# Optimization experiments

Hardware: AMD Instinct MI355X
Metric: run time of the kernel (lower is better)

## Reference

```python
"""Hybrid autoregressive decoder layer (Hymba-style parallel head groups).

Per layer: macaron half-step SwiGLU FFN -> parallel token mixer -> macaron half-step SwiGLU FFN.
Every sub-layer uses pre-RMSNorm, adaLN shift/scale/gate from the conditioning vector c, and a
plain residual add. The token mixer uses one combined input projection whose columns are split
into two head groups: (A) stick-breaking attention heads and (B) LongNet dilated sliding-window
attention heads with a shared T5 relative-position bias. Each group output is RMS-normalised
per head, the groups are concatenated, and one output projection maps back to D_MODEL.
A final RMSNorm is applied.

Inputs: x (BATCH, SEQ, D_MODEL) float32, c (BATCH, D_MODEL) float32, plus parameters.
Output: (BATCH, SEQ, D_MODEL).
"""
import math
import jax
import jax.numpy as jnp
from jax import lax
import numpy as np

D_MODEL = 1024
BATCH = 16
SEQ = 2048
DEPTH = 1

HEAD_DIM = 64
N_HEADS_SB = 8
N_HEADS_DIL = 8
D_SB = N_HEADS_SB * HEAD_DIM
D_DIL = N_HEADS_DIL * HEAD_DIM
D_MIX = D_SB + D_DIL
D_FF = 2816
DIL_CONFIGS = ((128, 1), (512, 4), (2048, 16))
BLOCK = 128
N_BUCKETS = 32
MAX_DISTANCE = 2048
N_MOD = 9
EPS = 1e-6
NEG_INF = -1e30


def rmsnorm(x, g):
    x32 = x.astype(jnp.float32)
    y = x32 * lax.rsqrt(jnp.mean(x32 * x32, axis=-1, keepdims=True) + EPS)
    return y.astype(x.dtype) * g


def modulate(x, g, shift, scale):
    return rmsnorm(x, g) * (1 + scale[:, None, :]) + shift[:, None, :]


def swiglu(h, w_gate, w_up, w_down):
    return (jax.nn.silu(h @ w_gate) * (h @ w_up)) @ w_down


def to_heads(a, n_heads):
    b, s, _ = a.shape
    return a.reshape(b, s, n_heads, HEAD_DIM).transpose(0, 2, 1, 3)


def from_heads(a):
    b, h, s, d = a.shape
    return a.transpose(0, 2, 1, 3).reshape(b, s, h * d)


def t5_causal_bucket(n):
    max_exact = N_BUCKETS // 2
    nf = np.maximum(n, 1).astype(np.float32)
    large = max_exact + (np.log(nf / max_exact) / math.log(MAX_DISTANCE / max_exact)
                         * (N_BUCKETS - max_exact)).astype(np.int32)
    large = np.minimum(large, N_BUCKETS - 1)
    return np.where(n < max_exact, n, large).astype(np.int32)


def stick_breaking_attention(q, k, v):
    b, h, s, dh = q.shape
    n_blk = s // BLOCK
    scale = dh ** -0.5
    key_pos = jnp.arange(s)

    def one_block(blk):
        qb = lax.dynamic_slice_in_dim(q, blk * BLOCK, BLOCK, axis=2)
        z = jnp.einsum('bhtd,bhsd->bhts', qb, k).astype(jnp.float32) * scale
        q_pos = blk * BLOCK + jnp.arange(BLOCK)
        causal = key_pos[None, :] < q_pos[:, None]
        log_not = jnp.where(causal, jax.nn.log_sigmoid(-z), 0.0)
        suffix = lax.cumsum(log_not, axis=3, reverse=True) - log_not
        w = jnp.where(causal, jnp.exp(jax.nn.log_sigmoid(z) + suffix), 0.0)
        return jnp.einsum('bhts,bhsd->bhtd', w.astype(v.dtype), v)

    out = lax.map(one_block, jnp.arange(n_blk))
    return out.transpose(1, 2, 0, 3, 4).reshape(b, h, s, dh)


def dilated_config(q, k, v, bias_table, window, dilation):
    b, h, s, dh = q.shape
    n_steps = window // dilation
    sub_len = s // dilation
    n_blk = -(-sub_len // BLOCK)
    pad = n_blk * BLOCK - sub_len

    def to_residue(a):
        a = a.reshape(b, h, sub_len, dilation, dh).transpose(0, 1, 3, 2, 4)
        a = jnp.pad(a, ((0, 0), (0, 0), (0, 0), (0, pad), (0, 0)))
        return a.reshape(b, h, dilation, n_blk, BLOCK, dh)

    def with_prev(a):
        prev = jnp.pad(a, ((0, 0), (0, 0), (0, 0), (1, 0), (0, 0), (0, 0)))[:, :, :, :-1]
        return jnp.concatenate([prev, a], axis=4)

    qr = to_residue(q)
    kb = with_prev(to_residue(k))
    vb = with_prev(to_residue(v))
    z = jnp.einsum('bhrnqd,bhrnkd->bhrnqk', qr, kb).astype(jnp.float32) * (dh ** -0.5)

    step = BLOCK + np.arange(BLOCK)[:, None] - np.arange(2 * BLOCK)[None, :]
    in_band = (step >= 0) & (step <= n_steps)
    has_prev = (np.arange(n_blk)[:, None, None] > 0) | (np.arange(2 * BLOCK)[None, None, :] >= BLOCK)
    valid = in_band[None] & has_prev

    bias = bias_table[t5_causal_bucket(np.arange(n_steps + 1) * dilation)]
    bias = bias[np.clip(step, 0, n_steps)].astype(jnp.float32)
    z = z + bias.transpose(2, 0, 1)[None, :, None, None]
    z = jnp.where(valid[None, None, None], z, NEG_INF)

    m = jnp.max(z, axis=-1, keepdims=True)
    e = jnp.exp(z - m)
    denom = jnp.sum(e, axis=-1)
    o = jnp.einsum('bhrnqk,bhrnkd->bhrnqd', e.astype(v.dtype), vb) / denom[..., None].astype(v.dtype)
    lse = m[..., 0] + jnp.log(denom)

    def from_residue(a):
        a = a.reshape(b, h, dilation, n_blk * BLOCK, a.shape[-1])[:, :, :, :sub_len]
        return a.transpose(0, 1, 3, 2, 4).reshape(b, h, s, a.shape[-1])

    return from_residue(o), from_residue(lse[..., None])[..., 0]


def dilated_attention(q, k, v, bias_table):
    outs, lses = [], []
    for window, dilation in DIL_CONFIGS:
        o, lse = dilated_config(q, k, v, bias_table, window, dilation)
        outs.append(o)
        lses.append(lse)
    alpha = jax.nn.softmax(jnp.stack(lses, axis=0), axis=0)
    return jnp.einsum('cbhs,cbhsd->bhsd', alpha.astype(q.dtype), jnp.stack(outs, axis=0))


def token_mixer(h, w_in, g_sb_out, g_dil_out, w_out, rel_bias):
    qkv = h @ w_in
    q_sb, k_sb, v_sb, q_dil, k_dil, v_dil = jnp.split(
        qkv, [D_SB, 2 * D_SB, 3 * D_SB, 3 * D_SB + D_DIL, 3 * D_SB + 2 * D_DIL], axis=-1)
    o_sb = stick_breaking_attention(to_heads(q_sb, N_HEADS_SB), to_heads(k_sb, N_HEADS_SB),
                                    to_heads(v_sb, N_HEADS_SB))
    o_dil = dilated_attention(to_heads(q_dil, N_HEADS_DIL), to_heads(k_dil, N_HEADS_DIL),
                              to_heads(v_dil, N_HEADS_DIL), rel_bias)
    o_sb = rmsnorm(o_sb, g_sb_out[:, None, :])
    o_dil = rmsnorm(o_dil, g_dil_out[:, None, :])
    o = jnp.concatenate([from_heads(o_sb), from_heads(o_dil)], axis=-1)
    return o @ w_out


def setup_inputs(seed: int = 0) -> dict:
    key = jax.random.key(seed)
    ks = jax.random.split(key, 20)
    f32 = jnp.float32

    def nrm(k, shape, scale):
        return jax.random.normal(k, shape, f32) * scale

    def gain(k, shape):
        return 1.0 + 0.05 * jax.random.normal(k, shape, f32)

    L, D = DEPTH, D_MODEL
    return {
        'x': nrm(ks[0], (BATCH, SEQ, D), 1.0),
        'c': nrm(ks[1], (BATCH, D), 1.0),
        'w_ada': nrm(ks[2], (L, D, N_MOD * D), 0.5 * D ** -0.5),
        'b_ada': nrm(ks[3], (L, N_MOD * D), 0.02),
        'g_ffn1': gain(ks[4], (L, D)),
        'w1_gate': nrm(ks[5], (L, D, D_FF), D ** -0.5),
        'w1_up': nrm(ks[6], (L, D, D_FF), D ** -0.5),
        'w1_down': nrm(ks[7], (L, D_FF, D), D_FF ** -0.5),
        'g_mix': gain(ks[8], (L, D)),
        'w_in': nrm(ks[9], (L, D, 3 * D_MIX), D ** -0.5),
        'g_sb_out': gain(ks[10], (L, N_HEADS_SB, HEAD_DIM)),
        'g_dil_out': gain(ks[11], (L, N_HEADS_DIL, HEAD_DIM)),
        'w_out': nrm(ks[12], (L, D_MIX, D), D_MIX ** -0.5),
        'rel_bias': nrm(ks[13], (N_BUCKETS, N_HEADS_DIL), 0.5),
        'g_ffn2': gain(ks[14], (L, D)),
        'w2_gate': nrm(ks[15], (L, D, D_FF), D ** -0.5),
        'w2_up': nrm(ks[16], (L, D, D_FF), D ** -0.5),
        'w2_down': nrm(ks[17], (L, D_FF, D), D_FF ** -0.5),
        'g_final': gain(ks[18], (D,)),
    }


def reference(x, c, w_ada, b_ada, g_ffn1, w1_gate, w1_up, w1_down, g_mix, w_in, g_sb_out,
              g_dil_out, w_out, rel_bias, g_ffn2, w2_gate, w2_up, w2_down, g_final):
    for l in range(DEPTH):
        mod = (jax.nn.silu(c) @ w_ada[l] + b_ada[l]).reshape(c.shape[0], N_MOD, D_MODEL)
        sh1, sc1, gt1, sh2, sc2, gt2, sh3, sc3, gt3 = [mod[:, i] for i in range(N_MOD)]
        h = modulate(x, g_ffn1[l], sh1, sc1)
        x = x + 0.5 * gt1[:, None, :] * swiglu(h, w1_gate[l], w1_up[l], w1_down[l])
        h = modulate(x, g_mix[l], sh2, sc2)
        x = x + gt2[:, None, :] * token_mixer(h, w_in[l], g_sb_out[l], g_dil_out[l], w_out[l], rel_bias)
        h = modulate(x, g_ffn2[l], sh3, sc3)
        x = x + 0.5 * gt3[:, None, :] * swiglu(h, w2_gate[l], w2_up[l], w2_down[l])
    return rmsnorm(x, g_final)
```

## Files before the change

### kernel.hip

```cpp
#include <hip/hip_runtime.h>
#include <cstdio>
#include <cstdint>
namespace pg8 {
#define PG8_LAS __attribute__((address_space(3)))
typedef unsigned short bf16_t;
typedef short bf16x8 __attribute__((ext_vector_type(8)));
typedef float f32x4 __attribute__((ext_vector_type(4)));
typedef unsigned u32x4 __attribute__((ext_vector_type(4)));
constexpr int BM = 256, BK = 64, HALF = 128, HTB = HALF * BK * 2  , STAGE_BYTES = 8 * HTB, NXCD = 8, WGM = 8;

__host__ __device__ __forceinline__ int lds_byte(int r, int c) { const int st = (r >> 4) * 2 + (c >> 5), rr = r & 15, cc = c & 31, ob = rr * 64 + cc * 2; return st * 1024 + (ob ^ (((ob >> 9) & 1) << 5)); }
__host__ __device__ __forceinline__ void stage_rc(int b, int& R, int& C) { const int st = b / 1024, sb = b % 1024, swz = sb ^ (((sb >> 9) & 1) << 5); R = (st >> 1) * 16 + swz / 64; C = (st & 1) * 32 + (swz % 64) / 2; }
__host__ __device__ __forceinline__ int perm32(int rho) { const int n = rho >> 4, i = rho & 15; return 8 * (i >> 2) + 4 * n + (i & 3); }

struct Unit { int pm, pn; };
struct Gemm { const bf16_t* A; const bf16_t* Bt; int M, N, K; };

struct StaticOrder {
    int nM, nN, nwg, G, c;
    __host__ __device__ void init(int M, int N, int G_, int c_) { nM = M / BM; nN = N / BM; nwg = nM * nN; G = G_; c = c_; }
    __host__ __device__ bool next(int i, Unit& u) const {
        const long L = (long)i * G + c; if (L >= nwg) return false;
        int wgid = (int)L; { const int q = nwg / NXCD, r = nwg % NXCD, xcd = wgid % NXCD, off = wgid / NXCD; wgid = (xcd < r ? xcd * (q + 1) : r * (q + 1) + (xcd - r) * q) + off; }
        const int nig = WGM * nN, gid = wgid / nig, fm = gid * WGM, gsz = (nM - fm) < WGM ? (nM - fm) : WGM;
// ... 11 lines not shown
__device__ __forceinline__ float silu1(float x) { return x * __builtin_amdgcn_rcpf(1.0f + __builtin_amdgcn_exp2f(-LOG2E * x)); }
__device__ __forceinline__ f32x4 silu4(f32x4 v) { f32x4 o; o.x = silu1(v.x); o.y = silu1(v.y); o.z = silu1(v.z); o.w = silu1(v.w); return o; }

struct EpiSwiGLU {
    static constexpr bool PERM = true, AFTER_DRAIN = false;
    bf16_t* H; const float* rowss; const float* bias;
    __device__ __forceinline__ void operator()(const f32x4 (&acc)[2][2][4][2], const Unit& u, int wr, int wc, int fr, int fq) const {
        const int row0 = u.pm * BM + wr * 64 + fr, b = u.pm >> 3;
        const int hc = u.pn * 128 + wc * 32 + 8 * fq;
        const float* bp = bias + (size_t)b * 5632 + u.pn * 256 + wc * 32 + 8 * fq;
        const f32x4 bg0 = *(const f32x4*)(bp), bg1 = *(const f32x4*)(bp + 4), bu0 = *(const f32x4*)(bp + 128), bu1 = *(const f32x4*)(bp + 132);
#pragma unroll
        for (int ai = 0; ai < 2; ++ai)
#pragma unroll
            for (int m = 0; m < 4; ++m) {
                const int r = row0 + ai * HALF + m * 16;
                const float rs = __builtin_amdgcn_rsqf(rowss[r] * (1.0f / 1024.0f) + RMS_EPS);
                const f32x4 g0 = acc[ai][0][m][0] * rs + bg0, g1 = acc[ai][0][m][1] * rs + bg1, u0 = acc[ai][1][m][0] * rs + bu0, u1 = acc[ai][1][m][1] * rs + bu1;
                const f32x4 h0 = silu4(g0) * u0, h1 = silu4(g1) * u1;
                u32x4 w; w.x = cvtpk(h0[0], h0[1]); w.y = cvtpk(h0[2], h0[3]); w.z = cvtpk(h1[0], h1[1]); w.w = cvtpk(h1[2], h1[3]);
                *(u32x4*)(H + (size_t)r * 2816 + hc) = w;
            }
    }
};
struct EpiQKV {
    static constexpr bool PERM = true, AFTER_DRAIN = false;
    bf16_t* O; const float* rowss; const float* bias;
    __device__ __forceinline__ void operator()(const f32x4 (&acc)[2][2][4][2], const Unit& u, int wr, int wc, int fr, int fq) const {
        const int row0 = u.pm * BM + wr * 64 + fr, b = u.pm >> 3;
        const int c0 = u.pn * BM + wc * 32 + 8 * fq;
        const float sc = (u.pn < 2 || u.pn == 6 || u.pn == 7) ? (0.125f * LOG2E) : 1.0f;
        const float* bp = bias + (size_t)b * 3072 + c0;
        f32x4 bv[2][2];
#pragma unroll
        for (int bj = 0; bj < 2; ++bj)
#pragma unroll
            for (int n = 0; n < 2; ++n) bv[bj][n] = *(const f32x4*)(bp + bj * HALF + 4 * n);
#pragma unroll
        for (int ai = 0; ai < 2; ++ai)
#pragma unroll
            for (int m = 0; m < 4; ++m) {
                const int r = row0 + ai * HALF + m * 16;
                const float rs = __builtin_amdgcn_rsqf(rowss[r] * (1.0f / 1024.0f) + RMS_EPS);
                bf16_t* rowp = O + (size_t)r * 3072 + c0;
#pragma unroll
                for (int bj = 0; bj < 2; ++bj) {
                    const f32x4 v0 = (acc[ai][bj][m][0] * rs + bv[bj][0]) * sc, v1 = (acc[ai][bj][m][1] * rs + bv[bj][1]) * sc;
                    u32x4 w; w.x = cvtpk(v0[0], v0[1]); w.y = cvtpk(v0[2], v0[3]); w.z = cvtpk(v1[0], v1[1]); w.w = cvtpk(v1[2], v1[3]);
                    *(u32x4*)(rowp + bj * HALF) = w;
                }
            }
    }
};
template <bool WRITE_XA> struct EpiResid {
    static constexpr bool PERM = false, AFTER_DRAIN = false;
    const float* base; float* out; bf16_t* xa; const float* gv; const float* av; float* rowss;
    __device__ __forceinline__ void operator()(const f32x4 (&acc)[2][2][4][2], const Unit& u, int wr, int wc, int fr, int fq) const {
        const int row0 = u.pm * BM + wr * 64 + fr, b = u.pm >> 3;
        const int c0 = u.pn * BM + wc * 32 + 4 * fq;
        f32x4 g[2][2], a[2][2];
#pragma unroll
        for (int bj = 0; bj < 2; ++bj)
#pragma unroll
            for (int n = 0; n < 2; ++n) { g[bj][n] = *(const f32x4*)(gv + (size_t)b * 1024 + c0 + bj * HALF + n * 16);
                if (WRITE_XA) a[bj][n] = *(const f32x4*)(av + (size_t)b * 1024 + c0 + bj * HALF + n * 16); }
#pragma unroll
        for (int ai = 0; ai < 2; ++ai)
#pragma unroll
            for (int m = 0; m < 4; ++m) {
                const int r = row0 + ai * HALF + m * 16; const size_t off = (size_t)r * 1024 + c0; float ss = 0.f;
#pragma unroll
                for (int bj = 0; bj < 2; ++bj)
#pragma unroll
                    for (int n = 0; n < 2; ++n) {
                        const f32x4 x = *(const f32x4*)(base + off + bj * HALF + n * 16);
                        const f32x4 xn = x + g[bj][n] * acc[ai][bj][m][n];
                        *(f32x4*)(out + off + bj * HALF + n * 16) = xn;
                        ss += (xn[0] * xn[0] + xn[1] * xn[1]) + (xn[2] * xn[2] + xn[3] * xn[3]);
                        if (WRITE_XA) { const f32x4 y = xn * a[bj][n]; u32x2 w; w.x = cvtpk(y[0], y[1]); w.y = cvtpk(y[2], y[3]); *(u32x2*)(xa + off + bj * HALF + n * 16) = w; }
                    }
                ss += __shfl_xor(ss, 16); ss += __shfl_xor(ss, 32);
                if (fq == 0) atomicAdd(rowss + r, ss);
                asm volatile("" ::: "memory");
            }
    }
};
template <class Epi, class Sched, bool ALIGN_EPI = false, bool SP2 = false>
__device__ __forceinline__ void gemm_phase(PG8_LAS unsigned char* lds, const Gemm g, const Sched& S, const Epi& E) {
    const int tid = threadIdx.x, wid = __builtin_amdgcn_readfirstlane(tid >> 6), lane = tid & 63, wr = wid >> 2, wc = wid & 3, fr = lane & 15, fq = lane >> 4;
    const int K = g.K, nt = K / BK;
    unsigned voffA[2], voffB[2];
#pragma unroll
    for (int i = 0; i < 2; ++i) { int R, C; stage_rc(tid * 16 + i * 8192, R, C); const int Rb = Epi::PERM ? ((R & ~31) + perm32(R & 31)) : R;
        voffA[i] = (unsigned)(R * K + C) * 2u; voffB[i] = (unsigned)(Rb * K + C) * 2u; }
    const size_t kstep = (size_t)(BK * 2);
    const size_t hstep = (size_t)HALF * K * 2;
    const size_t tstep = 2 * hstep;
    const unsigned ldsw = (unsigned)wid * 1024u;
    const int aoff = lds_byte(wr * 64 + fr, fq * 8), boff = lds_byte(wc * 32 + fr, fq * 8);
#define PG8_SA(b, h) (((b) * 2 + (h)) * HTB)
#define PG8_SB(b, h) ((4 + (b) * 2 + (h)) * HTB)
#define PG8_STAGE(bufoff, gbase, voff) do { _Pragma("unroll") for (int _i = 0; _i < 2; ++_i) \
        __builtin_amdgcn_global_load_lds((const unsigned*)((const char*)(gbase) + (voff)[_i]), (PG8_LAS unsigned*)(lds + (bufoff) + ldsw + _i * 8192), 16, 0, 0); } while (0)
#define PG8_LDA(dst, b, h) do { _Pragma("unroll") for (int m = 0; m < 4; ++m) _Pragma("unroll") for (int k = 0; k < 2; ++k) dst[m][k] = *(const PG8_LAS bf16x8*)(lds + PG8_SA(b, h) + aoff + m * 2048 + k * 1024); } while (0)
#define PG8_LDB(dst, b, h) do { _Pragma("unroll") for (int n = 0; n < 2; ++n) _Pragma("unroll") for (int k = 0; k < 2; ++k) dst[n][k] = *(const PG8_LAS bf16x8*)(lds + PG8_SB(b, h) + boff + n * 2048 + k * 1024); } while (0)
#define PG8_MMA(ai, bj, At, Bt) do { __builtin_amdgcn_s_setprio(1); _Pragma("unroll") for (int m = 0; m < 4; ++m) _Pragma("unroll") for (int n = 0; n < 2; ++n) _Pragma("unroll") for (int k = 0; k < 2; ++k) \
        acc[ai][bj][m][n] = __builtin_amdgcn_mfma_f32_16x16x32_bf16(Bt[n][k], At[m][k], acc[ai][bj][m][n], 0, 0, 0); __builtin_amdgcn_s_setprio(0); } while (0)
#define PG8_WAIT_V(n) asm volatile("s_waitcnt vmcnt(" #n ")" ::: "memory")
#define PG8_WAIT_L(n) asm volatile("s_waitcnt lgkmcnt(" #n ")" ::: "memory")
#define PG8_BAR __builtin_amdgcn_s_barrier()
#define PG8_SCHED __builtin_amdgcn_sched_barrier(0)
    Unit cur, nxt; int ui = 0;
    if (!S.next(0, cur)) return;
    f32x4 acc[2][2][4][2];
#pragma unroll
    for (int a = 0; a < 2; ++a)
#pragma unroll
        for (int b = 0; b < 2; ++b)
#pragma unroll
            for (int m = 0; m < 4; ++m)
#pragma unroll
                for (int n = 0; n < 2; ++n) acc[a][b][m][n] = (f32x4){0.f, 0.f, 0.f, 0.f};
    bf16x8 At[4][2], B0[2][2], B1[2][2];
    const char* cA = (const char*)g.A + (size_t)cur.pm * tstep; const char* cB = (const char*)g.Bt + (size_t)cur.pn * tstep;
    S.a_ready(cur);
    if constexpr (SP2) {
        PG8_STAGE(PG8_SB(0, 0), cB, voffB); PG8_STAGE(PG8_SB(0, 1), cB + hstep, voffB); PG8_STAGE(PG8_SA(0, 0), cA, voffA); PG8_STAGE(PG8_SA(0, 1), cA + hstep, voffA);
        if (wr == 1) PG8_BAR;
        PG8_WAIT_V(2); PG8_BAR;
        PG8_STAGE(PG8_SB(1, 0), cB + kstep, voffB); PG8_STAGE(PG8_SA(1, 0), cA + kstep, voffA); PG8_STAGE(PG8_SB(1, 1), cB + hstep + kstep, voffB);
        PG8_WAIT_V(6); PG8_BAR;
    } else {
        PG8_STAGE(PG8_SB(0, 0), cB, voffB); PG8_STAGE(PG8_SA(0, 0), cA, voffA); PG8_STAGE(PG8_SB(0, 1), cB + hstep, voffB); PG8_STAGE(PG8_SA(0, 1), cA + hstep, voffA);
        if (wr == 1) PG8_BAR;
        PG8_WAIT_V(4); PG8_BAR;
        PG8_STAGE(PG8_SB(1, 0), cB + kstep, voffB); PG8_STAGE(PG8_SA(1, 0), cA + kstep, voffA); PG8_STAGE(PG8_SB(1, 1), cB + hstep + kstep, voffB);
        PG8_WAIT_V(6); PG8_BAR;
// ... 28 lines not shown
            PG8_LDB(B0, 1, 0); PG8_SCHED; PG8_LDA(At, 1, 0); PG8_STAGE(PG8_SA(0, 1), a2 + hstep, voffA);
            PG8_WAIT_L(8); PG8_BAR; PG8_WAIT_L(0); PG8_MMA(0, 0, At, B0); PG8_BAR; PG8_SCHED;
            PG8_LDB(B1, 1, 1); PG8_STAGE(PG8_SB(1, 0), b3, voffB);
            PG8_BAR; PG8_WAIT_L(0); PG8_MMA(0, 1, At, B1); PG8_BAR;
            PG8_LDA(At, 1, 1); PG8_STAGE(PG8_SA(1, 0), a3, voffA);
            PG8_BAR; PG8_WAIT_L(0); PG8_MMA(1, 0, At, B0); PG8_BAR; PG8_SCHED;
            PG8_STAGE(PG8_SB(1, 1), b3 + hstep, voffB);
            PG8_WAIT_V(6); PG8_BAR; PG8_MMA(1, 1, At, B1); PG8_BAR;
            }
        }
        if constexpr (ALIGN_EPI) { if (wr == 0) PG8_BAR; }
        if constexpr (!Epi::AFTER_DRAIN) { E(acc, cur, wr, wc, fr, fq); S.done(cur); }
        if (!has_next) break;
#pragma unroll
        for (int a = 0; a < 2; ++a)
#pragma unroll
            for (int b = 0; b < 2; ++b)
#pragma unroll
                for (int m = 0; m < 4; ++m)
#pragma unroll
                    for (int n = 0; n < 2; ++n) acc[a][b][m][n] = (f32x4){0.f, 0.f, 0.f, 0.f};
        cur = nxt; cA = nA; cB = nB; ++ui;
        if constexpr (ALIGN_EPI) { if (wr == 1) PG8_BAR; }
    }
    PG8_WAIT_V(0);
    if constexpr (!ALIGN_EPI) { if (wr == 0) PG8_BAR; }
    PG8_BAR;
    if constexpr (Epi::AFTER_DRAIN) { E.fused(acc, cur, wr, wc, fr, fq, lds, wid, lane); S.done(cur); }
#undef PG8_SA
#undef PG8_SB
#undef PG8_STAGE
#undef PG8_LDA
#undef PG8_LDB
#undef PG8_MMA
#undef PG8_WAIT_V
#undef PG8_WAIT_L
#undef PG8_BAR
#undef PG8_SCHED
}
}

#ifndef PG8_SP2
#define PG8_SP2 true
#endif
#ifndef PG8_ALIGN
#define PG8_ALIGN true
#endif
constexpr int NWAVES = 8;
#ifndef MK_N_LAUNCHES
#define MK_N_LAUNCHES 1
#endif
constexpr int N_PHASES = 11;
constexpr int N_LAUNCHES = MK_N_LAUNCHES;
#ifndef SB_EXIT_THR
#define SB_EXIT_THR 64.0f
#endif

constexpr int BATCH = 16, SEQ = 2048, D = 1024, FF = 2816, NGU = 2 * FF, NQKV = 3072, NMOD = 9, HD = 64, NH = 8;
constexpr int M = BATCH * SEQ;
constexpr float RMS_EPS = 1e-6f, LOG2E = 1.4426950408889634f;

constexpr size_t MiB = 1u << 20;
constexpr size_t WS_CTL = 0, CTL_ZERO_BYTES = 2 * MiB;
constexpr size_t WS_ROWSS = 1 * MiB;
constexpr size_t WS_MOD = 2 * MiB;
constexpr size_t WS_VEC = 3 * MiB;
constexpr size_t WS_BIAS = 4 * MiB;
constexpr size_t WS_ROWSS1 = 5 * MiB;
constexpr size_t WS_W1GU = 6 * MiB, WS_W1D = 17 * MiB, WS_WIN = 23 * MiB, WS_WOUT = 29 * MiB, WS_W2GU = 31 * MiB, WS_W2D = 42 * MiB;
constexpr size_t WS_XA = 48 * MiB;
constexpr size_t WS_O = 112 * MiB;
constexpr size_t WS_HID = 176 * MiB;
constexpr size_t WS_QKV = 176 * MiB;
constexpr size_t WS_PC = 368 * MiB;
constexpr size_t WS_ML = 464 * MiB;
constexpr size_t WS_END = 470 * MiB;
static_assert(WS_W1GU + (size_t)NGU * D * 2 <= WS_W1D && WS_W1D + (size_t)D * FF * 2 <= WS_WIN && WS_WIN + (size_t)NQKV * D * 2 <= WS_WOUT && WS_WOUT + (size_t)D * D * 2 <= WS_W2GU &&
              WS_W2GU + (size_t)NGU * D * 2 <= WS_W2D && WS_W2D + (size_t)D * FF * 2 <= WS_XA && WS_XA + (size_t)M * D * 2 <= WS_O && WS_O + (size_t)M * D * 2 <= WS_HID &&
              WS_HID + (size_t)M * FF * 2 <= WS_PC && WS_QKV + (size_t)M * NQKV * 2 <= WS_PC && WS_PC + (size_t)3 * M * 512 * 2 <= WS_ML && WS_ML + (size_t)3 * M * 8 * 2 * 4 <= WS_END, "d_ws map");
constexpr int CW_TMO = 0, CW_CODE = 1;
constexpr int CW_BAR = 4096;

constexpr int RING_OFF = 0, RING_BYTES = 131072;
constexpr int LDSCTL_OFF = RING_BYTES, MISC_OFF = LDSCTL_OFF + 320;
constexpr int LDS_BYTES = 147456;
static_assert(MISC_OFF + 128 <= LDS_BYTES, "LDS map");

#define GAS __attribute__((address_space(1)))
#define LAS __attribute__((address_space(3)))
typedef unsigned short bf16;
typedef unsigned v4u __attribute__((ext_vector_type(4)));
typedef unsigned v2u __attribute__((ext_vector_type(2)));
typedef float f32x4 __attribute__((ext_vector_type(4)));
typedef float f32x2 __attribute__((ext_vector_type(2)));
typedef float f32x16 __attribute__((ext_vector_type(16)));
typedef short bf16x8 __attribute__((ext_vector_type(8)));
typedef short s16x4 __attribute__((ext_vector_type(4)));
typedef GAS unsigned gu32;
#define RLX_AGENT __ATOMIC_RELAXED, __HIP_MEMORY_SCOPE_AGENT
#define LDS_WAIT() asm volatile("s_waitcnt lgkmcnt(0)" ::: "memory")
#define VM_WAIT() asm volatile("s_waitcnt vmcnt(0)" ::: "memory")
using pg8::cvtpk;
__device__ __forceinline__ float bf2f(unsigned short h) { return __uint_as_float((unsigned)h << 16); }

#define XB_TMO      128
#define XB_XCNT(j)  (256  + 64 * (j))
// ... 229 lines not shown
#pragma unroll
    for (int d0 = 0; d0 < 4; ++d0) qf[d0] = *(const bf16x8*)(Qp + d0 * 16);
    f32x16 o0 = {}, o1 = {}; float m = -1e30f, l = 0.f;
    const lds_cptr vb = (lds_cptr)wl + ((lane >> 4) & 1) * 32 + (lane & 3) * 8 + (4 * hi + ((lane & 15) >> 2)) * 64;
    for (int ik0 = (i0 >= 128 ? i0 - 128 : 0); ik0 <= i0; ik0 += 32) {
        const bf16* kr = Kb + (size_t)(ik0 + r32) * kstride + hi * 8;
        bf16x8 kf[4];
#pragma unroll
        for (int d0 = 0; d0 < 4; ++d0) kf[d0] = *(const bf16x8*)(kr + d0 * 16);
        load_v_tile(wl, Vb + (size_t)ik0 * kstride, kstride, lane);
        f32x16 p = {};
#pragma unroll
        for (int d0 = 0; d0 < 4; ++d0) p = MFMA32(kf[d0], qf[d0], p);
        const int jb = 159 - (i0 - ik0) - r32 + 4 * hi;
        float mt = -1e30f;
#pragma unroll
        for (int r = 0; r < 16; ++r) { p[r] += tb[jb + (r & 3) + 8 * (r >> 2)]; mt = __builtin_fmaxf(mt, p[r]); }
        { const auto rr = __builtin_amdgcn_permlane32_swap(__float_as_uint(mt), __float_as_uint(mt), false, false); mt = __builtin_fmaxf(__uint_as_float(rr[0]), __uint_as_float(rr[1])); }
        const float mn = __builtin_fmaxf(m, mt), alpha = EX2(m - mn); m = mn;
        float ls = 0.f;
#pragma unroll
        for (int r = 0; r < 16; ++r) { p[r] = EX2(p[r] - mn); ls += p[r]; }
        l = l * alpha + ls;
#pragma unroll
        for (int r = 0; r < 16; ++r) { o0[r] *= alpha; o1[r] *= alpha; }
        pv_step(o0, o1, vb, p);
    }
    { const auto rr = __builtin_amdgcn_permlane32_swap(__float_as_uint(l), __float_as_uint(l), false, false); l = __uint_as_float(rr[0]) + __uint_as_float(rr[1]); }
    LAS char* st = wl + 4096;
    stage_o(st, o0, o1, 1.0f, nullptr, r32, hi);
    bf16* pc = PC + (size_t)cfg * M * 512;
#pragma unroll
    for (int i = 0; i < 4; ++i) { const int row = i * 8 + (lane >> 3), ch = lane & 7; const v4u v = *(const LAS v4u*)(st + row * 128 + ch * 16);
        *(v4u*)(pc + (rowb + (size_t)(i0 + row) * dl + res) * 512 + h * 64 + ch * 8) = v; }
    if (hi == 0) { f32x2 ml = {m, l}; *(f32x2*)(ML + (((size_t)cfg * M + rowb + (size_t)(i0 + r32) * dl + res) * 8 + h) * 2) = ml; }
}

struct Args {
    const float *x, *c, *w_ada, *b_ada, *g_ffn1, *w1_gate, *w1_up, *w1_down, *g_mix, *w_in, *g_sb_out, *g_dil_out, *w_out, *rel_bias, *g_ffn2, *w2_gate, *w2_up, *w2_down, *g_final;
    float* out; unsigned char* ws; int ph_lo, ph_hi;
};
__global__ void __launch_bounds__(NWAVES * 64, 2) layer_fwd(Args args) {
    extern __shared__ __attribute__((aligned(16))) unsigned char lds[];
    Frame F;
    F.lds = (LAS unsigned char*)lds;
    F.MISC = (volatile LAS unsigned*)(F.lds + MISC_OFF);
    F.tid = threadIdx.x; F.lane = F.tid & 63; F.wave = __builtin_amdgcn_readfirstlane(F.tid >> 6);
    F.G = gridDim.x; { const int bx = blockIdx.x; F.vcu = (F.G % 8 == 0) ? (bx % 8) * (F.G / 8) + bx / 8 : bx; }
    unsigned char* ws = args.ws;
    F.ctl = (gu32*)(ws + WS_CTL);
    float* const X = args.out;
    float* const rowss = (float*)(ws + WS_ROWSS);
    float* const modv = (float*)(ws + WS_MOD);
    float* const AV = (float*)(ws + WS_VEC); float* const GV = AV + 3 * 16 * 1024;
    float* const bias1 = (float*)(ws + WS_BIAS); float* const bias2 = bias1 + 16 * NGU; float* const bias3 = bias2 + 16 * NQKV;
    float* const rowss1 = (float*)(ws + WS_ROWSS1);
    bf16* const W1GU = (bf16*)(ws + WS_W1GU); bf16* const W1D = (bf16*)(ws + WS_W1D); bf16* const WIN = (bf16*)(ws + WS_WIN); bf16* const WOUT = (bf16*)(ws + WS_WOUT);
    bf16* const W2GU = (bf16*)(ws + WS_W2GU); bf16* const W2D = (bf16*)(ws + WS_W2D);
    bf16* const XA = (bf16*)(ws + WS_XA); bf16* const OB = (bf16*)(ws + WS_O); bf16* const HID = (bf16*)(ws + WS_HID); bf16* const QKV = (bf16*)(ws + WS_QKV);
    bf16* const PC = (bf16*)(ws + WS_PC); float* const ML = (float*)(ws + WS_ML);

    for (int u = F.tid; u < (LDS_BYTES - LDSCTL_OFF) / 4; u += NWAVES * 64) ((LAS unsigned*)(F.lds + LDSCTL_OFF))[u] = 0u;
    __syncthreads();
    XcdBarrier bar; bar.bar = (unsigned*)(F.ctl + CW_BAR); bar.x = 0; bar.st = nullptr;
    if (N_LAUNCHES == 1) bar = xcd_barrier_post((unsigned*)(F.ctl + CW_BAR), F.MISC + 8);
#define GRID_BAR() do { if (N_LAUNCHES == 1) xcd_barrier(bar); } while (0)
    const int lo = args.ph_lo, hi = args.ph_hi;
#define IN(k) (lo <= (k) && (k) < hi)
#define BOTH(k) (IN(k) && IN((k) + 1))
    const int gw = F.vcu * NWAVES + F.wave, NGW = F.G * NWAVES;
    LAS unsigned char* const ring = F.lds + RING_OFF;

    if (IN(0)) {
        for (int un = blockIdx.x; un < NMOD * D / 64; un += F.G)
            gemv16_unit(ring, args.w_ada, NMOD * D, 64 * un, args.c, D, true, modv, NMOD * D, 64 * un, args.b_ada, F.tid, F.wave, F.lane);
        LAS float* scr = (LAS float*)(ring + F.wave * 16384);
        constexpr int NITEMS = 3 * (D / 64) * (FF / 32) * 2 + (D / 64) * (NQKV / 32) + (D / 64) * (D / 32);
        for (int it = gw; it < NITEMS; it += NGW) {
            int r = it;
            if (p0_matrix(r, args.w1_gate, D, FF, W1GU, 1, scr, F.lane)) continue;
            if (p0_matrix(r, args.w1_up, D, FF, W1GU, 2, scr, F.lane)) continue;
            if (p0_matrix(r, args.w1_down, FF, D, W1D, 0, scr, F.lane)) continue;
            if (p0_matrix(r, args.w_in, D, NQKV, WIN, 0, scr, F.lane)) continue;
            if (p0_matrix(r, args.w_out, D, D, WOUT, 0, scr, F.lane)) continue;
            if (p0_matrix(r, args.w2_gate, D, FF, W2GU, 1, scr, F.lane)) continue;
            if (p0_matrix(r, args.w2_up, D, FF, W2GU, 2, scr, F.lane)) continue;
            p0_matrix(r, args.w2_down, FF, D, W2D, 0, scr, F.lane);
        }
        if (BOTH(0)) GRID_BAR();
    }

    if (IN(1)) {
        for (int un = blockIdx.x; un < 224; un += F.G) {
            int r = un;
            if (r < 44) { const int c0 = 64 * r; gemv16_unit(ring, args.w1_gate, FF, c0, modv + 0 * D, NMOD * D, false, bias1, NGU, (c0 >> 7) * 256 + (c0 & 127), nullptr, F.tid, F.wave, F.lane); continue; } r -= 44;
            if (r < 44) { const int c0 = 64 * r; gemv16_unit(ring, args.w1_up, FF, c0, modv + 0 * D, NMOD * D, false, bias1, NGU, (c0 >> 7) * 256 + (c0 & 127) + 128, nullptr, F.tid, F.wave, F.lane); continue; } r -= 44;
            if (r < 48) { const int c0 = 64 * r; gemv16_unit(ring, args.w_in, NQKV, c0, modv + 3 * D, NMOD * D, false, bias2, NQKV, c0, nullptr, F.tid, F.wave, F.lane); continue; } r -= 48;
            if (r < 44) { const int c0 = 64 * r; gemv16_unit(ring, args.w2_gate, FF, c0, modv + 6 * D, NMOD * D, false, bias3, NGU, (c0 >> 7) * 256 + (c0 & 127), nullptr, F.tid, F.wave, F.lane); continue; } r -= 44;
            { const int c0 = 64 * r; gemv16_unit(ring, args.w2_up, FF, c0, modv + 6 * D, NMOD * D, false, bias3, NGU, (c0 >> 7) * 256 + (c0 & 127) + 128, nullptr, F.tid, F.wave, F.lane); }
        }
        for (int i = blockIdx.x * (NWAVES * 64) + F.tid; i < 3 * 16 * 1024; i += F.G * NWAVES * 64) {
            const int s = i >> 14, b = (i >> 10) & 15, k = i & 1023;
            const float* gs = s == 0 ? args.g_ffn1 : (s == 1 ? args.g_mix : args.g_ffn2);
            AV[i] = gs[k] * (1.0f + modv[(size_t)b * NMOD * D + (3 * s + 1) * D + k]);
            GV[i] = modv[(size_t)b * NMOD * D + (3 * s + 2) * D + k] * (s == 1 ? 1.0f : 0.5f);
        }
        for (int m = gw; m < M; m += NGW) {
            const int b = m >> 11;
            const GAS f32x4* xr = (const GAS f32x4*)(args.x + (size_t)m * D) + F.lane;
            const f32x4* g4 = (const f32x4*)args.g_ffn1 + F.lane; const f32x4* s4 = (const f32x4*)(modv + (size_t)b * NMOD * D + 1 * D) + F.lane;
            f32x4 v[4]; float ss = 0.f;
#pragma unroll
            for (int j = 0; j < 4; ++j) { v[j] = xr[64 * j]; ss += (v[j].x * v[j].x + v[j].y * v[j].y) + (v[j].z * v[j].z + v[j].w * v[j].w); }
            ss = wave_sum(ss);
            if (F.lane == 0) rowss1[m] = ss;
            GAS v2u* o8 = (GAS v2u*)(XA + (size_t)m * D) + F.lane;
#pragma unroll
            for (int j = 0; j < 4; ++j) { const f32x4 a = g4[64 * j] * (1.0f + s4[64 * j]); const f32x4 y = v[j] * a; v2u w; w.x = cvtpk(y.x, y.y); w.y = cvtpk(y.z, y.w); o8[64 * j] = w; }
        }
        if (BOTH(1)) GRID_BAR();
    }

    if (IN(2)) {
        pg8::Gemm g{XA, W1GU, M, NGU, D}; pg8::StaticOrder S; S.init(M, NGU, F.G, (int)blockIdx.x);
        pg8::EpiSwiGLU E{HID, rowss1, bias1};
        pg8::gemm_phase<pg8::EpiSwiGLU, pg8::StaticOrder, PG8_ALIGN, PG8_SP2>(ring, g, S, E);
        if (BOTH(2)) GRID_BAR();
    }
    if (IN(3)) {
        pg8::Gemm g{HID, W1D, M, D, FF}; pg8::StaticOrder S; S.init(M, D, F.G, (int)blockIdx.x);
        pg8::EpiResid<true> E{args.x, X, XA, GV + 0 * 16384, AV + 1 * 16384, rowss + 0 * M};
        pg8::gemm_phase<pg8::EpiResid<true>, pg8::StaticOrder, PG8_ALIGN, PG8_SP2>(ring, g, S, E);
        if (BOTH(3)) GRID_BAR();
    }
    if (IN(4)) {
        pg8::Gemm g{XA, WIN, M, NQKV, D}; pg8::StaticOrder S; S.init(M, NQKV, F.G, (int)blockIdx.x);
        pg8::EpiQKV E{QKV, rowss + 0 * M, bias2};
        pg8::gemm_phase<pg8::EpiQKV, pg8::StaticOrder, PG8_ALIGN, PG8_SP2>(ring, g, S, E);
        if (BOTH(4)) GRID_BAR();
    }
    if (IN(5)) {
        LAS char* wl = (LAS char*)(ring + F.wave * 16384);
        constexpr int NSB = BATCH * NH * 64, NDIL = BATCH * NH * 3 * 64;
        for (int un = gw; un < NSB + NDIL; un += NGW) {
            if (un < NSB) { const int qt = un & 63, bh = un >> 6; sb_unit(QKV, OB, args.g_sb_out, bh >> 3, bh & 7, qt, wl, F.lane); }
            else { const int v = un - NSB; const int qt = v & 63, w3 = v >> 6; const int cfg = w3 % 3, bh = w3 / 3; dil_unit(QKV, PC, ML, args.rel_bias, bh >> 3, bh & 7, cfg, qt, wl, F.lane); }
        }
        if (BOTH(5)) GRID_BAR();
    }
    if (IN(6)) {
        const int hh = F.lane >> 3;
        for (int tok = gw; tok < M; tok += NGW) {
            v4u ov[3]; f32x2 ml[3];
#pragma unroll
            for (int cf = 0; cf < 3; ++cf) { ov[cf] = *(const v4u*)(PC + ((size_t)cf * M + tok) * 512 + F.lane * 8); ml[cf] = *(const f32x2*)(ML + (((size_t)cf * M + tok) * 8 + hh) * 2); }
            const float mx = __builtin_fmaxf(__builtin_fmaxf(ml[0].x, ml[1].x), ml[2].x);
            float wgt[3], den = 0.f;
#pragma unroll
            for (int cf = 0; cf < 3; ++cf) { wgt[cf] = EX2(ml[cf].x - mx); den += wgt[cf] * ml[cf].y; }
            const float rden = 1.0f / den;
            float o[8]; float ss = 0.f;
#pragma unroll
            for (int j = 0; j < 8; ++j) { float a = 0.f;
#pragma unroll
                for (int cf = 0; cf < 3; ++cf) { const unsigned wd = ov[cf][j >> 1]; a += wgt[cf] * bf2f((unsigned short)((j & 1) ? (wd >> 16) : (wd & 0xffffu))); }
                o[j] = a * rden; ss += o[j] * o[j]; }
            ss += __shfl_xor(ss, 1); ss += __shfl_xor(ss, 2); ss += __shfl_xor(ss, 4);
            const float rn = __builtin_amdgcn_rsqf(ss * (1.0f / 64.0f) + RMS_EPS);
            const f32x4 g0 = *(const f32x4*)(args.g_dil_out + F.lane * 8), g1 = *(const f32x4*)(args.g_dil_out + F.lane * 8 + 4);
            v4u w; w.x = cvtpk(o[0] * rn * g0.x, o[1] * rn * g0.y); w.y = cvtpk(o[2] * rn * g0.z, o[3] * rn * g0.w); w.z = cvtpk(o[4] * rn * g1.x, o[5] * rn * g1.y); w.w = cvtpk(o[6] * rn * g1.z, o[7] * rn * g1.w);
            *(v4u*)(OB + (size_t)tok * D + 512 + F.lane * 8) = w;
        }
        if (BOTH(6)) GRID_BAR();
    }
    if (IN(7)) {
        pg8::Gemm g{OB, WOUT, M, D, D}; pg8::StaticOrder S; S.init(M, D, F.G, (int)blockIdx.x);
        pg8::EpiResid<true> E{X, X, XA, GV + 1 * 16384, AV + 2 * 16384, rowss + 1 * M};
        pg8::gemm_phase<pg8::EpiResid<true>, pg8::StaticOrder, PG8_ALIGN, PG8_SP2>(ring, g, S, E);
        if (BOTH(7)) GRID_BAR();
    }
    if (IN(8)) {
        pg8::Gemm g{XA, W2GU, M, NGU, D}; pg8::StaticOrder S; S.init(M, NGU, F.G, (int)blockIdx.x);
        pg8::EpiSwiGLU E{HID, rowss + 1 * M, bias3};
        pg8::gemm_phase<pg8::EpiSwiGLU, pg8::StaticOrder, PG8_ALIGN, PG8_SP2>(ring, g, S, E);
        if (BOTH(8)) GRID_BAR();
    }
    if (IN(9)) {
        pg8::Gemm g{HID, W2D, M, D, FF}; pg8::StaticOrder S; S.init(M, D, F.G, (int)blockIdx.x);
        pg8::EpiResid<false> E{X, X, nullptr, GV + 2 * 16384, nullptr, rowss + 2 * M};
        pg8::gemm_phase<pg8::EpiResid<false>, pg8::StaticOrder, PG8_ALIGN, PG8_SP2>(ring, g, S, E);
        if (BOTH(9)) GRID_BAR();
    }
    if (IN(10)) {
        const f32x4* g4 = (const f32x4*)args.g_final + F.lane;
        for (int m = gw; m < M; m += NGW) {
            GAS f32x4* xr = (GAS f32x4*)(X + (size_t)m * D) + F.lane;
            const float rs = __builtin_amdgcn_rsqf(rowss[2 * M + m] * (1.0f / 1024.0f) + RMS_EPS);
#pragma unroll
            for (int j = 0; j < 4; ++j) { const f32x4 v = xr[64 * j]; xr[64 * j] = v * rs * g4[64 * j]; }
        }
    }
#undef IN
#undef BOTH
#undef GRID_BAR
}

extern "C" void kernel_launch(void* const* d_in, const int* in_sizes, int n_in, void* d_out, int out_size, void* d_ws, size_t ws_size, hipStream_t stream) {
    static int grid = 0;
    if (grid == 0) {
        if (n_in != 19 || in_sizes[0] != M * D || out_size != M * D || ws_size < WS_END) { fprintf(stderr, "kernel_launch: built for 19 inputs, x/out of %d floats, >= %zu bytes of workspace; got n_in %d, in0 %d, out %d, ws %zu; nothing launched\n", M * D, (size_t)WS_END, n_in, n_in > 0 ? in_sizes[0] : -1, out_size, ws_size); grid = -1; return; }
        int dev = 0, cus = 0, per_cu = 0;
        if (hipGetDevice(&dev) != hipSuccess || hipDeviceGetAttribute(&cus, hipDeviceAttributeMultiprocessorCount, dev) != hipSuccess) { fprintf(stderr, "kernel_launch: hipGetDevice / hipDeviceGetAttribute failed\n"); grid = -1; return; }
        if (hipFuncSetAttribute((const void*)layer_fwd, hipFuncAttributeMaxDynamicSharedMemorySize, LDS_BYTES) != hipSuccess) { fprintf(stderr, "kernel_launch: hipFuncSetAttribute failed\n"); grid = -1; return; }
        if (hipOccupancyMaxActiveBlocksPerMultiprocessor(&per_cu, (const void*)layer_fwd, NWAVES * 64, LDS_BYTES) != hipSuccess || per_cu < 1)
            fprintf(stderr, "kernel_launch: note: occupancy query reports %d workgroups per CU\n", per_cu);
        (void)hipGetLastError();
        grid = cus;
    }
    if (grid < 0) return;
    if (hipMemsetAsync((char*)d_ws + WS_CTL, 0, CTL_ZERO_BYTES, stream) != hipSuccess) { fprintf(stderr, "kernel_launch: hipMemsetAsync failed\n"); return; }
    Args a{};
    a.x = (const float*)d_in[0]; a.c = (const float*)d_in[1]; a.w_ada = (const float*)d_in[2]; a.b_ada = (const float*)d_in[3]; a.g_ffn1 = (const float*)d_in[4];
    a.w1_gate = (const float*)d_in[5]; a.w1_up = (const float*)d_in[6]; a.w1_down = (const float*)d_in[7]; a.g_mix = (const float*)d_in[8]; a.w_in = (const float*)d_in[9];
    a.g_sb_out = (const float*)d_in[10]; a.g_dil_out = (const float*)d_in[11]; a.w_out = (const float*)d_in[12]; a.rel_bias = (const float*)d_in[13]; a.g_ffn2 = (const float*)d_in[14];
    a.w2_gate = (const float*)d_in[15]; a.w2_up = (const float*)d_in[16]; a.w2_down = (const float*)d_in[17]; a.g_final = (const float*)d_in[18];
    a.out = (float*)d_out; a.ws = (unsigned char*)d_ws;
    for (int li = 0; li < N_LAUNCHES; ++li) {
        a.ph_lo = (N_LAUNCHES == 1) ? 0 : li; a.ph_hi = (N_LAUNCHES == 1) ? N_PHASES : li + 1;
        hipLaunchKernelGGL(layer_fwd, dim3(grid), dim3(NWAVES * 64), LDS_BYTES, stream, a);
        const hipError_t le = hipPeekAtLastError();
        if (le != hipSuccess) { fprintf(stderr, "kernel_launch: launch %d failed: %s\n", li, hipGetErrorName(le)); break; }
    }
}
```

Before: 1.745 ms.

## Keep residual stream only as modulated bf16 and reconstruct via inverse scale

The residual epilogues no longer store the fp32 residual X after the first FFN and the mixer. Instead they keep only the bf16 modulated activation XA and rebuild the residual by multiplying by a precomputed reciprocal of the adaLN scale (IA). Only the final FFN writes fp32 X. This removes fp32 residual reads and writes between phases, at the cost of carrying the residual in bf16, which lowers precision and breaks if the scale is near zero. The epilogue also switches to a permuted column layout with 8-wide contiguous stores and adds a PROBE_DUP macro for repeating phases in timing experiments, off by default.

```diff
diff --git a/kernel.hip b/kernel.hip
--- a/kernel.hip
+++ b/kernel.hip
@@ -87,37 +87,38 @@
             }
     }
 };
-template <bool WRITE_XA> struct EpiResid {
-    static constexpr bool PERM = false, AFTER_DRAIN = false;
-    const float* base; float* out; bf16_t* xa; const float* gv; const float* av; float* rowss;
+template <int MODE> struct EpiResid {
+    static constexpr bool PERM = true, AFTER_DRAIN = false;
+    const float* basef; bf16_t* y; float* outf; const float* gv; const float* av; const float* ia; float* rowss;
     __device__ __forceinline__ void operator()(const f32x4 (&acc)[2][2][4][2], const Unit& u, int wr, int wc, int fr, int fq) const {
         const int row0 = u.pm * BM + wr * 64 + fr, b = u.pm >> 3;
-        const int c0 = u.pn * BM + wc * 32 + 4 * fq;
-        f32x4 g[2][2], a[2][2];
-#pragma unroll
-        for (int bj = 0; bj < 2; ++bj)
-#pragma unroll
-            for (int n = 0; n < 2; ++n) { g[bj][n] = *(const f32x4*)(gv + (size_t)b * 1024 + c0 + bj * HALF + n * 16);
-                if (WRITE_XA) a[bj][n] = *(const f32x4*)(av + (size_t)b * 1024 + c0 + bj * HALF + n * 16); }
-#pragma unroll
-        for (int ai = 0; ai < 2; ++ai)
-#pragma unroll
-            for (int m = 0; m < 4; ++m) {
-                const int r = row0 + ai * HALF + m * 16; const size_t off = (size_t)r * 1024 + c0; float ss = 0.f;
-#pragma unroll
-                for (int bj = 0; bj < 2; ++bj)
-#pragma unroll
-                    for (int n = 0; n < 2; ++n) {
-                        const f32x4 x = *(const f32x4*)(base + off + bj * HALF + n * 16);
-                        const f32x4 xn = x + g[bj][n] * acc[ai][bj][m][n];
-                        *(f32x4*)(out + off + bj * HALF + n * 16) = xn;
-                        ss += (xn[0] * xn[0] + xn[1] * xn[1]) + (xn[2] * xn[2] + xn[3] * xn[3]);
-                        if (WRITE_XA) { const f32x4 y = xn * a[bj][n]; u32x2 w; w.x = cvtpk(y[0], y[1]); w.y = cvtpk(y[2], y[3]); *(u32x2*)(xa + off + bj * HALF + n * 16) = w; }
-                    }
-                ss += __shfl_xor(ss, 16); ss += __shfl_xor(ss, 32);
-                if (fq == 0) atomicAdd(rowss + r, ss);
-                asm volatile("" ::: "memory");
-            }
+        const int c0 = u.pn * BM + wc * 32 + 8 * fq;
+#pragma unroll
+        for (int bj = 0; bj < 2; ++bj) {
+            const int c = c0 + bj * HALF; const size_t vo = (size_t)b * 1024 + c;
+            const f32x4 g0 = *(const f32x4*)(gv + vo), g1 = *(const f32x4*)(gv + vo + 4);
+            f32x4 a0, a1, i0, i1;
+            if (MODE != 2) { a0 = *(const f32x4*)(av + vo); a1 = *(const f32x4*)(av + vo + 4); }
+            if (MODE != 0) { i0 = *(const f32x4*)(ia + vo); i1 = *(const f32x4*)(ia + vo + 4); }
+#pragma unroll
+            for (int ai = 0; ai < 2; ++ai)
+#pragma unroll
+                for (int m = 0; m < 4; ++m) {
+                    const int r = row0 + ai * HALF + m * 16; const size_t off = (size_t)r * 1024 + c;
+                    f32x4 x0, x1;
+                    if (MODE == 0) { x0 = *(const f32x4*)(basef + off); x1 = *(const f32x4*)(basef + off + 4); }
+                    else { const u32x4 w = *(const u32x4*)(y + off);
+                        x0 = (f32x4){__uint_as_float(w.x << 16), __uint_as_float(w.x & 0xffff0000u), __uint_as_float(w.y << 16), __uint_as_float(w.y & 0xffff0000u)} * i0;
+                        x1 = (f32x4){__uint_as_float(w.z << 16), __uint_as_float(w.z & 0xffff0000u), __uint_as_float(w.w << 16), __uint_as_float(w.w & 0xffff0000u)} * i1; }
+                    x0 = x0 + g0 * acc[ai][bj][m][0]; x1 = x1 + g1 * acc[ai][bj][m][1];
+                    float ss = (x0[0] * x0[0] + x0[1] * x0[1]) + (x0[2] * x0[2] + x0[3] * x0[3]) + (x1[0] * x1[0] + x1[1] * x1[1]) + (x1[2] * x1[2] + x1[3] * x1[3]);
+                    if (MODE == 2) { *(f32x4*)(outf + off) = x0; *(f32x4*)(outf + off + 4) = x1; }
+                    else { const f32x4 y0 = x0 * a0, y1 = x1 * a1; u32x4 w; w.x = cvtpk(y0[0], y0[1]); w.y = cvtpk(y0[2], y0[3]); w.z = cvtpk(y1[0], y1[1]); w.w = cvtpk(y1[2], y1[3]); *(u32x4*)(y + off) = w; }
+                    ss += __shfl_xor(ss, 16); ss += __shfl_xor(ss, 32);
+                    if (fq == 0) atomicAdd(rowss + r, ss);
+                    if (m & 1) asm volatile("" ::: "memory");
+                }
+        }
     }
 };
 template <class Epi, class Sched, bool ALIGN_EPI = false, bool SP2 = false>
@@ -252,6 +253,9 @@
 #endif
 constexpr int N_PHASES = 11;
 constexpr int N_LAUNCHES = MK_N_LAUNCHES;
+#ifndef PROBE_DUP
+#define PROBE_DUP 0
+#endif
 #ifndef SB_EXIT_THR
 #define SB_EXIT_THR 64.0f
 #endif
@@ -587,7 +591,7 @@
     float* const X = args.out;
     float* const rowss = (float*)(ws + WS_ROWSS);
     float* const modv = (float*)(ws + WS_MOD);
-    float* const AV = (float*)(ws + WS_VEC); float* const GV = AV + 3 * 16 * 1024;
+    float* const AV = (float*)(ws + WS_VEC); float* const GV = AV + 3 * 16 * 1024; float* const IA = GV + 3 * 16 * 1024;
     float* const bias1 = (float*)(ws + WS_BIAS); float* const bias2 = bias1 + 16 * NGU; float* const bias3 = bias2 + 16 * NQKV;
     float* const rowss1 = (float*)(ws + WS_ROWSS1);
     bf16* const W1GU = (bf16*)(ws + WS_W1GU); bf16* const W1D = (bf16*)(ws + WS_W1D); bf16* const WIN = (bf16*)(ws + WS_WIN); bf16* const WOUT = (bf16*)(ws + WS_WOUT);
@@ -606,7 +610,7 @@
     const int gw = F.vcu * NWAVES + F.wave, NGW = F.G * NWAVES;
     LAS unsigned char* const ring = F.lds + RING_OFF;
 
-    if (IN(0)) {
+    if (IN(0)) for (int rep_ = 0; rep_ <= ((PROBE_DUP >> 0) & 1); ++rep_) {
         for (int un = blockIdx.x; un < NMOD * D / 64; un += F.G)
             gemv16_unit(ring, args.w_ada, NMOD * D, 64 * un, args.c, D, true, modv, NMOD * D, 64 * un, args.b_ada, F.tid, F.wave, F.lane);
         LAS float* scr = (LAS float*)(ring + F.wave * 16384);
@@ -625,7 +629,7 @@
         if (BOTH(0)) GRID_BAR();
     }
 
-    if (IN(1)) {
+    if (IN(1)) for (int rep_ = 0; rep_ <= ((PROBE_DUP >> 1) & 1); ++rep_) {
         for (int un = blockIdx.x; un < 224; un += F.G) {
             int r = un;
             if (r < 44) { const int c0 = 64 * r; gemv16_unit(ring, args.w1_gate, FF, c0, modv + 0 * D, NMOD * D, false, bias1, NGU, (c0 >> 7) * 256 + (c0 & 127), nullptr, F.tid, F.wave, F.lane); continue; } r -= 44;
@@ -637,7 +641,8 @@
         for (int i = blockIdx.x * (NWAVES * 64) + F.tid; i < 3 * 16 * 1024; i += F.G * NWAVES * 64) {
             const int s = i >> 14, b = (i >> 10) & 15, k = i & 1023;
             const float* gs = s == 0 ? args.g_ffn1 : (s == 1 ? args.g_mix : args.g_ffn2);
-            AV[i] = gs[k] * (1.0f + modv[(size_t)b * NMOD * D + (3 * s + 1) * D + k]);
+            const float av_ = gs[k] * (1.0f + modv[(size_t)b * NMOD * D + (3 * s + 1) * D + k]);
+            AV[i] = av_; IA[i] = 1.0f / av_;
             GV[i] = modv[(size_t)b * NMOD * D + (3 * s + 2) * D + k] * (s == 1 ? 1.0f : 0.5f);
         }
         for (int m = gw; m < M; m += NGW) {
@@ -656,7 +661,7 @@
         if (BOTH(1)) GRID_BAR();
     }
 
-    if (IN(2)) {
+    if (IN(2)) for (int rep_ = 0; rep_ <= ((PROBE_DUP >> 2) & 1); ++rep_) {
         pg8::Gemm g{XA, W1GU, M, NGU, D}; pg8::StaticOrder S; S.init(M, NGU, F.G, (int)blockIdx.x);
         pg8::EpiSwiGLU E{HID, rowss1, bias1};
         pg8::gemm_phase<pg8::EpiSwiGLU, pg8::StaticOrder, PG8_ALIGN, PG8_SP2>(ring, g, S, E);
@@ -664,17 +669,17 @@
     }
     if (IN(3)) {
         pg8::Gemm g{HID, W1D, M, D, FF}; pg8::StaticOrder S; S.init(M, D, F.G, (int)blockIdx.x);
-        pg8::EpiResid<true> E{args.x, X, XA, GV + 0 * 16384, AV + 1 * 16384, rowss + 0 * M};
-        pg8::gemm_phase<pg8::EpiResid<true>, pg8::StaticOrder, PG8_ALIGN, PG8_SP2>(ring, g, S, E);
+        pg8::EpiResid<0> E{args.x, XA, nullptr, GV + 0 * 16384, AV + 1 * 16384, nullptr, rowss + 0 * M};
+        pg8::gemm_phase<pg8::EpiResid<0>, pg8::StaticOrder, PG8_ALIGN, PG8_SP2>(ring, g, S, E);
         if (BOTH(3)) GRID_BAR();
     }
-    if (IN(4)) {
+    if (IN(4)) for (int rep_ = 0; rep_ <= ((PROBE_DUP >> 4) & 1); ++rep_) {
         pg8::Gemm g{XA, WIN, M, NQKV, D}; pg8::StaticOrder S; S.init(M, NQKV, F.G, (int)blockIdx.x);
         pg8::EpiQKV E{QKV, rowss + 0 * M, bias2};
         pg8::gemm_phase<pg8::EpiQKV, pg8::StaticOrder, PG8_ALIGN, PG8_SP2>(ring, g, S, E);
         if (BOTH(4)) GRID_BAR();
     }
-    if (IN(5)) {
+    if (IN(5)) for (int rep_ = 0; rep_ <= ((PROBE_DUP >> 5) & 1); ++rep_) {
         LAS char* wl = (LAS char*)(ring + F.wave * 16384);
         constexpr int NSB = BATCH * NH * 64, NDIL = BATCH * NH * 3 * 64;
         for (int un = gw; un < NSB + NDIL; un += NGW) {
@@ -683,7 +688,7 @@
         }
         if (BOTH(5)) GRID_BAR();
     }
-    if (IN(6)) {
+    if (IN(6)) for (int rep_ = 0; rep_ <= ((PROBE_DUP >> 6) & 1); ++rep_) {
         const int hh = F.lane >> 3;
         for (int tok = gw; tok < M; tok += NGW) {
             v4u ov[3]; f32x2 ml[3];
@@ -710,11 +715,11 @@
     }
     if (IN(7)) {
         pg8::Gemm g{OB, WOUT, M, D, D}; pg8::StaticOrder S; S.init(M, D, F.G, (int)blockIdx.x);
-        pg8::EpiResid<true> E{X, X, XA, GV + 1 * 16384, AV + 2 * 16384, rowss + 1 * M};
-        pg8::gemm_phase<pg8::EpiResid<true>, pg8::StaticOrder, PG8_ALIGN, PG8_SP2>(ring, g, S, E);
+        pg8::EpiResid<1> E{nullptr, XA, nullptr, GV + 1 * 16384, AV + 2 * 16384, IA + 1 * 16384, rowss + 1 * M};
+        pg8::gemm_phase<pg8::EpiResid<1>, pg8::StaticOrder, PG8_ALIGN, PG8_SP2>(ring, g, S, E);
         if (BOTH(7)) GRID_BAR();
     }
-    if (IN(8)) {
+    if (IN(8)) for (int rep_ = 0; rep_ <= ((PROBE_DUP >> 8) & 1); ++rep_) {
         pg8::Gemm g{XA, W2GU, M, NGU, D}; pg8::StaticOrder S; S.init(M, NGU, F.G, (int)blockIdx.x);
         pg8::EpiSwiGLU E{HID, rowss + 1 * M, bias3};
         pg8::gemm_phase<pg8::EpiSwiGLU, pg8::StaticOrder, PG8_ALIGN, PG8_SP2>(ring, g, S, E);
@@ -722,8 +727,8 @@
     }
     if (IN(9)) {
         pg8::Gemm g{HID, W2D, M, D, FF}; pg8::StaticOrder S; S.init(M, D, F.G, (int)blockIdx.x);
-        pg8::EpiResid<false> E{X, X, nullptr, GV + 2 * 16384, nullptr, rowss + 2 * M};
-        pg8::gemm_phase<pg8::EpiResid<false>, pg8::StaticOrder, PG8_ALIGN, PG8_SP2>(ring, g, S, E);
+        pg8::EpiResid<2> E{nullptr, XA, X, GV + 2 * 16384, nullptr, IA + 2 * 16384, rowss + 2 * M};
+        pg8::gemm_phase<pg8::EpiResid<2>, pg8::StaticOrder, PG8_ALIGN, PG8_SP2>(ring, g, S, E);
         if (BOTH(9)) GRID_BAR();
     }
     if (IN(10)) {
```

Result: faster. 1.655 ms (-5.2%).
